# Kernel tuning notes

Measured on AMD Instinct MI355X. Metric: run time of the kernel, lower is better.

Reference implementation:

```python
"""Hybrid parallel-branch diffusion backbone trunk (DEPTH layers) over latent tokens with an un-noised context prefix.

Inputs:
  x      (BATCH, SEQ, D_MODEL)     noisy latent tokens (raster order over a grid of width GRID_W)
  c      (BATCH, D_MODEL)          per-sample conditioning vector (timestep + pooled condition)
  ctx    (BATCH, CTX_LEN, D_MODEL) context tokens (prefix of the same trunk)
  c_ctx  (D_MODEL,)                learned constant conditioning for context tokens
  per-layer weights stacked on a leading DEPTH axis.
Output:
  (BATCH, SEQ, D_MODEL) latent stream after DEPTH layers.

Each layer: sandwich-normed adaLN-modulated token-mixing sub-layer made of four parallel
branches (bidirectional multi-scale retention, 2-D Fourier mixing, chunked spatial-gating MLP,
short gated convolution) fed by one combined input projection, merged by per-channel sigmoid
gates and one output projection; then a sandwich-normed adaLN-modulated SwiGLU FFN.
"""
import jax, jax.numpy as jnp
from jax import lax

D_MODEL = 2048
BATCH = 8
SEQ = 4096
DEPTH = 4

CTX_LEN = 256
GRID_W = 64
MIX_W = 512
N_BRANCH = 4
GROUP_DIM = 128
N_GROUPS = MIX_W // GROUP_DIM
RET_CHUNK = 128
SGU_CHUNK = 128
CONV_W = 3
D_FF = -(-8 * D_MODEL // (3 * 256)) * 256
ROPE_BASE = 10000.0
RET_DECAY_EXP0 = 5
EPS = 1e-6

Q_OFF = 0
K_OFF = MIX_W
V_OFF = 2 * MIX_W
G_OFF = 3 * MIX_W
F_OFF = 4 * MIX_W
U_OFF = 5 * MIX_W
SC_OFF = 7 * MIX_W
GATE_OFF = 10 * MIX_W
IN_W = GATE_OFF + N_BRANCH * D_MODEL


def rmsnorm(x, g):
    xf = x.astype(jnp.float32)
    y = xf * lax.rsqrt(jnp.mean(xf * xf, axis=-1, keepdims=True) + EPS)
    return (y * g.astype(jnp.float32)).astype(x.dtype)


def group_rms(z):
    zf = z.astype(jnp.float32)
    return zf * lax.rsqrt(jnp.mean(zf * zf, axis=-1, keepdims=True) + EPS)


def modulate(h, shift, scale):
    return h * (1 + scale) + shift


def adaln(cond, w, b):
    m = jax.nn.silu(cond) @ w + b
    return jnp.split(m, 6, axis=-1)


def _rotate(x, pos):
    n = x.shape[-1]
    freqs = ROPE_BASE ** (-jnp.arange(0, n, 2, dtype=jnp.float32) / n)
    ang = pos.astype(jnp.float32)[:, None] * freqs[None, :]
    cos = jnp.cos(ang)[:, None, :].astype(x.dtype)
    sin = jnp.sin(ang)[:, None, :].astype(x.dtype)
    x1, x2 = x[..., : n // 2], x[..., n // 2:]
    return jnp.concatenate([x1 * cos - x2 * sin, x1 * sin + x2 * cos], axis=-1)


def rope_2d(x):
    L = x.shape[1]
    t = jnp.arange(L)
    h = x.shape[-1] // 2
    return jnp.concatenate([_rotate(x[..., :h], t // GRID_W), _rotate(x[..., h:], t % GRID_W)], axis=-1)


def retention_scan(q, k, v, log_g, s0):
    """Chunkwise-recurrent retention in the forward order. q,k,v (B,L,H,d) f32; log_g (H,); s0 (B,H,d,d)."""
    Bsz, L, H, d = q.shape
    C = RET_CHUNK
    n = L // C
    lg = log_g.astype(jnp.float32)
    qc = q.reshape(Bsz, n, C, H, d)
    kc = k.reshape(Bsz, n, C, H, d)
    vc = v.reshape(Bsz, n, C, H, d)
    i = jnp.arange(C, dtype=jnp.float32)
    rel = i[:, None] - i[None, :]
    decay = jnp.where(rel >= 0, jnp.exp(lg[:, None, None] * jnp.maximum(rel, 0.0)[None]), 0.0)
    scores = jnp.einsum('bnihd,bnjhd->bnhij', qc, kc) * decay[None, None]
    inner = jnp.einsum('bnhij,bnjhd->bnihd', scores, vc)
    k_w = jnp.exp(lg[None, :] * (C - 1 - i)[:, None])
    ds = jnp.einsum('bnjhd,bnjhe->nbhde', kc * k_w[None, None, :, :, None], vc)
    chunk_decay = jnp.exp(lg * C)[None, :, None, None]

    def step(s, ds_n):
        return chunk_decay * s + ds_n, s

    _, s_prev = lax.scan(step, s0.astype(jnp.float32), ds)
    q_w = jnp.exp(lg[None, :] * (i + 1)[:, None])
    cross = jnp.einsum('bnihd,nbhde->bnihe', qc * q_w[None, None, :, :, None], s_prev)
    return (inner + cross).reshape(Bsz, L, H, d)


def retention_state(k, v, log_g):
    """Final forward-order retention state after a whole sequence: sum_m gamma^(L-1-m) k_m v_m^T."""
    L = k.shape[1]
    lg = log_g.astype(jnp.float32)
    w = jnp.exp(lg[None, :] * (L - 1 - jnp.arange(L, dtype=jnp.float32))[:, None])
    return jnp.einsum('blhd,blhe->bhde', k * w[None, :, :, None], v)


def bidir_retention(q, k, v, log_g2, s0_f, s0_b):
    fwd = retention_scan(q, k, v, log_g2[0], s0_f)
    bwd = retention_scan(jnp.flip(q, 1), jnp.flip(k, 1), jnp.flip(v, 1), log_g2[1], s0_b)
    return fwd + jnp.flip(bwd, 1)


def ctx_states(kv, log_g2):
    Bsz, L, _ = kv.shape
    k = kv[..., :MIX_W].astype(jnp.float32).reshape(Bsz, L, N_GROUPS, GROUP_DIM) * GROUP_DIM ** -0.5
    v = kv[..., MIX_W:].astype(jnp.float32).reshape(Bsz, L, N_GROUPS, GROUP_DIM)
    s_f = retention_state(k, v, log_g2[0])
    s_b = retention_state(jnp.flip(k, 1), jnp.flip(v, 1), log_g2[1])
    return s_f, s_b


def fourier_mix(z):
    Bsz, L, _ = z.shape
    zg = z.astype(jnp.float32).reshape(Bsz, L, N_GROUPS, GROUP_DIM)
    y = jnp.fft.fftn(zg, axes=(1, 3), norm="ortho").real
    return y.reshape(Bsz, L, MIX_W).astype(z.dtype)


def spatial_gating(z, w_s, b_s):
    Bsz, L, _ = z.shape
    z = jax.nn.gelu(z)
    u, v = z[..., :MIX_W], z[..., MIX_W:]
    vg = v.astype(jnp.float32).reshape(Bsz, L // SGU_CHUNK, SGU_CHUNK, N_GROUPS, GROUP_DIM)
    mu = jnp.mean(vg, axis=-1, keepdims=True)
    var = jnp.mean(jnp.square(vg - mu), axis=-1, keepdims=True)
    vg = (vg - mu) * lax.rsqrt(var + EPS)
    s = jnp.einsum('bnpgc,gqp->bnqgc', vg, w_s.astype(jnp.float32)) \
        + jnp.transpose(b_s.astype(jnp.float32))[None, None, :, :, None]
    return (u.astype(jnp.float32) * s.reshape(Bsz, L, MIX_W)).astype(z.dtype)


def conv3(y, w):
    C = y.shape[-1]
    return lax.conv_general_dilated(y, w[:, None, :].astype(y.dtype), window_strides=(1,),
                                    padding=((CONV_W // 2, CONV_W // 2),),
                                    dimension_numbers=('NWC', 'WIO', 'NWC'), feature_group_count=C)


def short_conv_mix(z, w, is_latent):
    Bsz, L, _ = z.shape
    b, cg, xv = z[..., :MIX_W], z[..., MIX_W:2 * MIX_W], z[..., 2 * MIX_W:]
    y = cg * xv
    if is_latent:
        rows = L // GRID_W
        y = conv3(y.reshape(Bsz * rows, GRID_W, MIX_W), w).reshape(Bsz, L, MIX_W)
    else:
        y = conv3(y, w)
    return b * y


def token_mix(proj, log_g2, conv_w, sgu_w, sgu_b, w_branch, w_out, s0_f, s0_b, is_latent):
    Bsz, L, _ = proj.shape
    heads = lambda z: z.astype(jnp.float32).reshape(Bsz, L, N_GROUPS, GROUP_DIM)
    q = heads(proj[..., Q_OFF:Q_OFF + MIX_W])
    k = heads(proj[..., K_OFF:K_OFF + MIX_W]) * GROUP_DIM ** -0.5
    v = heads(proj[..., V_OFF:V_OFF + MIX_W])
    g = proj[..., G_OFF:G_OFF + MIX_W]
    if is_latent:
        q, k = rope_2d(q), rope_2d(k)
    ret = bidir_retention(q, k, v, log_g2, s0_f, s0_b)
    y_a = jax.nn.silu(g) * group_rms(ret).reshape(Bsz, L, MIX_W).astype(g.dtype)
    y_b = fourier_mix(proj[..., F_OFF:F_OFF + MIX_W])
    y_c = spatial_gating(proj[..., U_OFF:U_OFF + 2 * MIX_W], sgu_w, sgu_b)
    y_d = short_conv_mix(proj[..., SC_OFF:SC_OFF + 3 * MIX_W], conv_w, is_latent)
    branches = jnp.stack([y_a, y_b, y_c, y_d], axis=2).astype(proj.dtype)
    gates = jax.nn.sigmoid(proj[..., GATE_OFF:].reshape(Bsz, L, N_BRANCH, D_MODEL))
    merged = jnp.sum(gates * jnp.einsum('blnm,nmd->blnd', branches, w_branch), axis=2)
    return merged @ w_out


def swiglu(h, w1, w2):
    a = h @ w1
    return (jax.nn.silu(a[..., :D_FF]) * a[..., D_FF:]) @ w2


def setup_inputs(seed: int = 0) -> dict:
    key = jax.random.key(seed)
    ks = jax.random.split(key, 16)
    f32 = jnp.float32
    nrm = lambda k, s: jax.random.normal(k, s, f32)
    base_lg = jnp.log1p(-jnp.exp2(-(RET_DECAY_EXP0 + jnp.arange(N_GROUPS, dtype=f32))))
    return {
        "x": nrm(ks[0], (BATCH, SEQ, D_MODEL)),
        "c": nrm(ks[1], (BATCH, D_MODEL)),
        "ctx": nrm(ks[2], (BATCH, CTX_LEN, D_MODEL)),
        "c_ctx": nrm(ks[3], (D_MODEL,)),
        "ada_w": nrm(ks[4], (DEPTH, D_MODEL, 6 * D_MODEL)) * (0.5 * D_MODEL ** -0.5),
        "ada_b": nrm(ks[5], (DEPTH, 6 * D_MODEL)) * 0.01,
        "norm_g": 1.0 + 0.02 * nrm(ks[6], (DEPTH, 4, D_MODEL)),
        "w_in": nrm(ks[7], (DEPTH, D_MODEL, IN_W)) * D_MODEL ** -0.5,
        "ret_log_decay": base_lg[None, None, :] * (1.0 + 0.05 * nrm(ks[8], (DEPTH, 2, N_GROUPS))),
        "conv_w": nrm(ks[9], (DEPTH, CONV_W, MIX_W)) * CONV_W ** -0.5,
        "sgu_w": nrm(ks[10], (DEPTH, N_GROUPS, SGU_CHUNK, SGU_CHUNK)) * SGU_CHUNK ** -0.5,
        "sgu_b": 0.02 * nrm(ks[11], (DEPTH, N_GROUPS, SGU_CHUNK)),
        "w_branch": nrm(ks[12], (DEPTH, N_BRANCH, MIX_W, D_MODEL)) * MIX_W ** -0.5,
        "w_out": nrm(ks[13], (DEPTH, D_MODEL, D_MODEL)) * D_MODEL ** -0.5,
        "ffn_w_in": nrm(ks[14], (DEPTH, D_MODEL, 2 * D_FF)) * D_MODEL ** -0.5,
        "ffn_w_out": nrm(ks[15], (DEPTH, D_FF, D_MODEL)) * D_FF ** -0.5,
    }


def reference(x, c, ctx, c_ctx, ada_w, ada_b, norm_g, w_in, ret_log_decay, conv_w, sgu_w, sgu_b,
              w_branch, w_out, ffn_w_in, ffn_w_out):
    for l in range(DEPTH):
        last = l == DEPTH - 1
        sx1, cx1, gx1, sx2, cx2, gx2 = [m[:, None, :] for m in adaln(c, ada_w[l], ada_b[l])]
        sc1, cc1, gc1, sc2, cc2, gc2 = adaln(c_ctx, ada_w[l], ada_b[l])

        hc = modulate(rmsnorm(ctx, norm_g[l, 0]), sc1, cc1)
        if last:
            kv_c = hc @ w_in[l][:, K_OFF:V_OFF + MIX_W]
        else:
            proj_c = hc @ w_in[l]
            kv_c = proj_c[..., K_OFF:V_OFF + MIX_W]
        s_f, s_b = ctx_states(kv_c, ret_log_decay[l])

        hx = modulate(rmsnorm(x, norm_g[l, 0]), sx1, cx1)
        mix_x = token_mix(hx @ w_in[l], ret_log_decay[l], conv_w[l], sgu_w[l], sgu_b[l],
                          w_branch[l], w_out[l], s_f, s_b, True)
        x = x + gx1 * rmsnorm(mix_x, norm_g[l, 1])
        hx = modulate(rmsnorm(x, norm_g[l, 2]), sx2, cx2)
        x = x + gx2 * rmsnorm(swiglu(hx, ffn_w_in[l], ffn_w_out[l]), norm_g[l, 3])

        if not last:
            zero_s = jnp.zeros_like(s_f)
            mix_c = token_mix(proj_c, ret_log_decay[l], conv_w[l], sgu_w[l], sgu_b[l],
                              w_branch[l], w_out[l], zero_s, zero_s, False)
            ctx = ctx + gc1 * rmsnorm(mix_c, norm_g[l, 1])
            hc = modulate(rmsnorm(ctx, norm_g[l, 2]), sc2, cc2)
            ctx = ctx + gc2 * rmsnorm(swiglu(hc, ffn_w_in[l], ffn_w_out[l]), norm_g[l, 3])
    return x
```

## Files before the change

### kernel.hip

```cpp
#include <hip/hip_runtime.h>
#include <cstdio>
#include <cstdint>

#ifndef PROBE_REP
#define PROBE_REP 0
#endif
#ifndef MK_PER_PHASE_LAUNCH
#define MK_PER_PHASE_LAUNCH 0
#endif

namespace pg8 {
#define PG8_LAS __attribute__((address_space(3)))
typedef unsigned short bf16_t;
typedef short bf16x8 __attribute__((ext_vector_type(8)));
typedef float f32x4 __attribute__((ext_vector_type(4)));
typedef unsigned u32x4 __attribute__((ext_vector_type(4)));
typedef int i32x4 __attribute__((ext_vector_type(4)));
constexpr int BM = 256, BK = 64, HALF = 128, HTB = HALF * BK * 2, STAGE_BYTES = 8 * HTB, NXCD = 8, WGM = 8;

__host__ __device__ __forceinline__ int lds_byte(int r, int c) { const int st = (r >> 4) * 2 + (c >> 5), rr = r & 15, cc = c & 31, ob = rr * 64 + cc * 2; return st * 1024 + (ob ^ (((ob >> 9) & 1) << 5)); }
__host__ __device__ __forceinline__ void stage_rc(int b, int& R, int& C) { const int st = b / 1024, sb = b % 1024, swz = sb ^ (((sb >> 9) & 1) << 5); R = (st >> 1) * 16 + swz / 64; C = (st & 1) * 32 + (swz % 64) / 2; }
__host__ __device__ __forceinline__ int perm32(int rho) { const int n = rho >> 4, i = rho & 15; return 8 * (i >> 2) + 4 * n + (i & 3); }

struct Unit { int row0, col0, z, nt; const char* a; const char* b; };
// ... 445 lines not shown
            u32x4 gw[4][2];
#pragma unroll
            for (int m = 0; m < 4; ++m)
#pragma unroll
                for (int bj = 0; bj < 2; ++bj) gw[m][bj] = *(const u32x4*)(gbase + ((ai * 4 + m) * 2 + bj) * 512);
#pragma unroll
            for (int m = 0; m < 4; ++m)
#pragma unroll
                for (int bj = 0; bj < 2; ++bj) { const u32x4 g = gw[m][bj];
                    const f32x4 s0 = (f32x4){bflo(g.x), bfhi(g.x), bflo(g.y), bfhi(g.y)}, s1 = (f32x4){bflo(g.z), bfhi(g.z), bflo(g.w), bfhi(g.w)};
                    *(u32x4*)((char*)M + ablk(rowb + ai * 128 + m * 16, colb + bj * 128, DM)) = pack8(acc[ai][bj][m][0] * s0, acc[ai][bj][m][1] * s1); }
        }
        return false;
    }
};

template <int NN> struct TileSched {
    int nlat, ntot, cpn0, G, c, nt, ksplit, colbase, kstepB, kstepA; const char* A; const char* B; size_t at, bt;
    __device__ __forceinline__ void init(int cpn0_, int cnN, int G_, int c_, const void* A_, size_t at_, const void* B_, size_t bt_, int nt_, int ksplit_ = 1, int colbase_ = 0, int kstepB_ = 128, int kstepA_ = 128) {
        kstepA = kstepA_; kstepB = kstepB_; colbase = colbase_; nlat = 128 * NN; ntot = nlat + 8 * cnN * ksplit_; cpn0 = cpn0_; G = G_; c = c_; A = (const char*)A_; B = (const char*)B_; at = at_; bt = bt_; nt = nt_; ksplit = ksplit_; }
    __device__ __forceinline__ bool next(int i, Unit& u) const {
        const int L = i * G + c; if (L >= ntot) return false; int pm, pn; size_t koff = 0, koffB = 0; u.z = 0; u.nt = nt;
        if (L < nlat) pg8::map_tile<128, NN>(L, pm, pn);
        else if (ksplit == 1) { const int r = L - nlat; pm = 128 + (r & 7); pn = cpn0 + (r >> 3); }
        else { const int r = L - nlat, ks = r & 3, tl = r >> 2; pm = 128 + (tl & 7); pn = cpn0 + (tl >> 3); u.nt = nt >> 2; u.z = 1 + ks; koff = (size_t)ks * (nt >> 2) * kstepA; koffB = (size_t)ks * (nt >> 2) * kstepB; }
        u.row0 = pm * 256; u.col0 = colbase + pn * 256; u.a = A + (size_t)pm * at + koff; u.b = B + (size_t)pn * bt + koffB; return true; }
};
struct YSched {
    int nM, ntiles, G, c; const char* A; const char* B;
    __device__ __forceinline__ bool next(int i, Unit& u) const {
        const int j = i >> 2, n = i & 3, T = j * G + c; if (T >= ntiles) return false; int pm, pn;
        if (G == 256) { const int x = c & 7, lc = c >> 3; pn = lc & 7; pm = (j < 4) ? 32 * j + 4 * x + (lc >> 3) : 128 + x; }
        else { pn = T & 7; pm = T >> 3; }
        u.row0 = pm * 256; u.col0 = pn * 256; u.z = n; u.nt = MIXW / 64; u.a = A + ((size_t)n * RT * MIXW + (size_t)pm * 256 * MIXW) * 2; u.b = B + ((size_t)(n * DM + pn * 256) * MIXW) * 2; return true; }
};
struct DftSchedL {
    int G, c; const char* A; const char* B;
    __device__ __forceinline__ bool next(int i, Unit& u) const {
        const int L = i * G + c; if (L >= 256) return false;
        const int x = L & 7, li = L >> 3, pm = 4 * (x & 3) + (li & 3), bn = li >> 2, b = 4 * (x >> 2) + (bn >> 1), pn = bn & 1;
        u.row0 = b * SEQ + pm * 256; u.col0 = pn * 256; u.z = 0; u.nt = 4096 / 64; u.a = A + (size_t)pm * 256 * 4096 * 2; u.b = B + ((size_t)(b * 512 + pn * 256) * 4096) * 2; return true; }
};
struct DftSchedC {
    int G, c; const char* A; const char* B;
    __device__ __forceinline__ bool next(int i, Unit& u) const {
        const int L = i * G + c; if (L >= 16) return false; const int b = L >> 1, pn = L & 1;
        u.row0 = RL + b * CTXL; u.col0 = pn * 256; u.z = 0; u.nt = 512 / 64; u.a = A; u.b = B + ((size_t)(b * 512 + pn * 256) * 512) * 2; return true; }
};

struct Frame {
    LAS unsigned char* lds; int tid, lane, wave, G, c;
    unsigned char* ws; const float* in[16]; float* out;
};
__device__ __forceinline__ float wave_sum(float v) {
#pragma unroll
    for (int o = 1; o < 64; o <<= 1) v += __shfl_xor(v, o);
    return v;
}
__device__ __forceinline__ int chunk_row(int b, int ci) { return ci < 2 ? RL + b * CTXL + ci * 128 : b * SEQ + (ci - 2) * 128; }
__device__ __forceinline__ void decode_item(int it, bool lat_only, int& b, int& h, int& ci) {
    if (lat_only) { b = it >> 7; const int r = it & 127; h = r >> 5; ci = 2 + (r & 31); }
    else { b = it / 136; const int r = it % 136; h = r / NCH; ci = r % NCH; }
}

__device__ __forceinline__ int dst_row(int kind, int n) {
    if (kind == 0 && n < GATE_OFF) { int c = n; if (n < 2 * MIXW) { const int i = n & 127, hh = i >> 6, ii = i & 63, e = ii >> 5, j = ii & 31; c = (n & ~127) + 64 * hh + 2 * j + e; }
        return (c & ~255) + 128 * ((c >> 5) & 1) + 32 * ((c >> 6) & 3) + (c & 31); }
    if (kind == 0) {
        if (n >= GATE_OFF) { const int gc = n - GATE_OFF, gn = gc >> 11, d = gc & (DM - 1), pg = d >> 6, dl = d & 63, fq = 2 * ((dl >> 2) & 1) + ((dl >> 3) & 1);
            return GATE_OFF + 256 * pg + 128 * (gn >> 1) + 32 * (dl >> 4) + 8 * fq + 4 * (gn & 1) + (dl & 3); }
        return n; }
    if (kind == 3) return (n & ~255) + 128 * ((n >> 5) & 1) + 32 * ((n >> 6) & 3) + (n & 31);
    if (kind == 2) { if (n < DFF) return 256 * (n >> 7) + (n & 127); const int m = n - DFF; return 256 * (m >> 7) + 128 + (m & 127); }
    return n;
}
__device__ __forceinline__ size_t blk_off(int n, int kb, int kbytes) {
    const int q = n & 31, s = (n & ~31) + 16 * ((q >> 2) & 1) + 4 * (q >> 3) + (q & 3);
    return ((size_t)(s >> 4) * (kbytes >> 6) + (kb >> 6)) * 1024 + (s & 15) * 64 + (kb & 63);
}
__device__ __forceinline__ void cv_load_tile(const float* W, int N, int k0, int n0, LAS float* scr, int lane) {
// ... 148 lines not shown
            } else {
#pragma unroll
                for (int j = 0; j < 8; ++j) { const u32x2 yw = *(const u32x2*)(P.Y + (size_t)row * DM + j * 256 + 4 * F.lane); yv[j] = (f32x4){bflo(yw.x), bfhi(yw.x), bflo(yw.y), bfhi(yw.y)}; }
            }
#pragma unroll
            for (int j = 0; j < 8; ++j) ss += (yv[j][0] * yv[j][0] + yv[j][1] * yv[j][1]) + (yv[j][2] * yv[j][2] + yv[j][3] * yv[j][3]);
            const float rstd = __builtin_amdgcn_rsqf(wave_sum(ss) * (1.f / DM) + EPS);
#pragma unroll
            for (int j = 0; j < 8; ++j) { const f32x4 va = *(const LAS f32x4*)(V + j * 256 + 4 * F.lane);
                xv[j] += va * (yv[j] * rstd);
                if (xout) *(f32x4*)(xout + xo + j * 256 + 4 * F.lane) = xv[j]; }
        }
        if (P.lnext >= 0) {
            float ss = 0.f;
#pragma unroll
            for (int j = 0; j < 8; ++j) ss += (xv[j][0] * xv[j][0] + xv[j][1] * xv[j][1]) + (xv[j][2] * xv[j][2] + xv[j][3] * xv[j][3]);
            const float rstd = __builtin_amdgcn_rsqf(wave_sum(ss) * (1.f / DM) + EPS);
#pragma unroll
            for (int j = 0; j < 8; ++j) { const f32x4 vb = *(const LAS f32x4*)(V + DM + j * 256 + 4 * F.lane), vc = *(const LAS f32x4*)(V + 2 * DM + j * 256 + 4 * F.lane);
                const f32x4 h = xv[j] * rstd * vb + vc; u32x2 o; o.x = pk2(h[0], h[1]); o.y = pk2(h[2], h[3]);
                *(u32x2*)(P.HX + (size_t)row * DM + j * 256 + 4 * F.lane) = o;
                if (P.HX8) { unsigned w8 = 0u; w8 = __builtin_amdgcn_cvt_pk_fp8_f32(h[0], h[1], w8, false); w8 = __builtin_amdgcn_cvt_pk_fp8_f32(h[2], h[3], w8, true); *(unsigned*)(P.HX8 + (size_t)row * DM + j * 256 + 4 * F.lane) = w8; } }
        }
    }
}
__device__ __forceinline__ void row_pass(Frame& F, const RowPass& P) {
    for (int blk = F.c; blk < RL / 128; blk += F.G) row_block(F, P, blk * 128, 128, (blk * 128) / SEQ, P.xl_in, P.xl_out, 0);
    if (P.do_ctx) for (int blk = F.c; blk < RC / 8; blk += F.G) row_block(F, P, RL + blk * 8, 8, NB, P.xc_in, P.xc_out, RL);
    __syncthreads();
}

__device__ __forceinline__ void conv_body(Frame& F, int l, int nrows) {
    const bf16* P = (const bf16*)(F.ws + WS_PROJ); bf16* BR = (bf16*)(F.ws + WS_BUFB); const float* cw = F.in[9] + (size_t)l * 3 * MIXW;
    const int gt = F.c * NTHR + F.tid, NGT = F.G * NTHR;
    for (int idx = gt; idx < nrows * 64; idx += NGT) {
        const int r = idx >> 6, c8 = (idx & 63) * 8; bool hl, hr;
        if (r < RL) { const int col = r & 63; hl = col > 0; hr = col < 63; } else { const int t = (r - RL) & (CTXL - 1); hl = t > 0; hr = t < CTXL - 1; }
        const bf16* pr = P + (size_t)r * INW;
        float y[3][8];
#pragma unroll
        for (int k = 0; k < 3; ++k) { const bool ok = (k == 1) || (k == 0 ? hl : hr);
            if (ok) { const bf16* q = pr + (ptrdiff_t)(k - 1) * INW; const u32x4 cwd = *(const u32x4*)(q + SCC_OFF + c8), xw = *(const u32x4*)(q + SCX_OFF + c8);
                y[k][0] = bflo(cwd.x) * bflo(xw.x); y[k][1] = bfhi(cwd.x) * bfhi(xw.x); y[k][2] = bflo(cwd.y) * bflo(xw.y); y[k][3] = bfhi(cwd.y) * bfhi(xw.y);
                y[k][4] = bflo(cwd.z) * bflo(xw.z); y[k][5] = bfhi(cwd.z) * bfhi(xw.z); y[k][6] = bflo(cwd.w) * bflo(xw.w); y[k][7] = bfhi(cwd.w) * bfhi(xw.w); }
            else {
#pragma unroll
                for (int e = 0; e < 8; ++e) y[k][e] = 0.f; } }
        const u32x4 bw = *(const u32x4*)(pr + SCB_OFF + c8);
        const float bv[8] = {bflo(bw.x), bfhi(bw.x), bflo(bw.y), bfhi(bw.y), bflo(bw.z), bfhi(bw.z), bflo(bw.w), bfhi(bw.w)};
        float o[8];
#pragma unroll
        for (int e = 0; e < 8; ++e) o[e] = bv[e] * (cw[c8 + e] * y[0][e] + cw[MIXW + c8 + e] * y[1][e] + cw[2 * MIXW + c8 + e] * y[2][e]);
        u32x4 ow; ow.x = pk2(o[0], o[1]); ow.y = pk2(o[2], o[3]); ow.z = pk2(o[4], o[5]); ow.w = pk2(o[6], o[7]);
        *(u32x4*)(BR + (size_t)3 * RT * MIXW + (size_t)r * MIXW + c8) = ow;
    }
}
__device__ __forceinline__ void scan_body(Frame& F, int l) {
    const bf16* DS = (const bf16*)(F.ws + WS_BUFA); bf16* ST = (bf16*)(F.ws + WS_ST);
    const int gt = F.c * NTHR + F.tid, NGT = F.G * NTHR;
    for (int idx = gt; idx < NB * NGRP * 2 * (GD * GD / 4); idx += NGT) {
        const int e4 = (idx & (GD * GD / 4 - 1)) * 4, bhd = __builtin_amdgcn_readfirstlane(idx >> 12), dir = bhd & 1, h = (bhd >> 1) & 3;
        const float cd = __expf(F.in[8][(l * 2 + dir) * NGRP + h] * 128.f);
        const size_t base = (size_t)bhd * NCH * (GD * GD);
        f32x4 s = (f32x4){0.f, 0.f, 0.f, 0.f};
#pragma unroll
        for (int hb = 0; hb < 1; ++hb) {
            u32x2 dw[NCH];
#pragma unroll
            for (int k = 0; k < NCH; ++k) { const int st = k, ci = (dir == 0) ? st : (st < 2 ? 1 - st : NCH + 1 - st); dw[k] = *(const u32x2*)(DS + base + (size_t)ci * (GD * GD) + e4); }
#pragma unroll
            for (int k = 0; k < NCH; ++k) {
                const int st = k, ci = (dir == 0) ? st : (st < 2 ? 1 - st : NCH + 1 - st);
                u32x2 o; o.x = pk2(s[0], s[1]); o.y = pk2(s[2], s[3]); *(u32x2*)(ST + base + (size_t)ci * (GD * GD) + e4) = o;
                const f32x4 d = (f32x4){bflo(dw[k].x), bfhi(dw[k].x), bflo(dw[k].y), bfhi(dw[k].y)};
                s = s * cd + d;
            }
        }
    }
}

typedef short s16x4 __attribute__((ext_vector_type(4)));
typedef short bf16x8 __attribute__((ext_vector_type(8)));
__device__ __forceinline__ unsigned lds_addr(const LAS void* p) { return (unsigned)(size_t)p; }
template <int PITCH> __device__ __forceinline__ void load_tile_p(LAS bf16* dst, const bf16* src, size_t ld, int tid) {
#pragma unroll
    for (int i = 0; i < 4; ++i) { const int idx = tid + 512 * i, row = idx >> 4, ch = idx & 15;
        const u32x4 v = *(const u32x4*)(src + (size_t)row * ld + ch * 8); *(LAS u32x4*)(dst + row * PITCH + ch * 8) = v; }
}
// ... 51 lines not shown
    {
        const unsigned va = lds_addr(VS) + (unsigned)((4 * g + q4) * 288 + p4 * 8);
#pragma unroll
        for (int jb = 0; jb < 4; ++jb) { s16x4 lo[8], hi[8]; tr_frags8<16 * 288>(lo, hi, va + jb * 32 * 288);
#pragma unroll
            for (int e = 0; e < 8; ++e) o[e] = MFMA16(FRAG8(lo, hi, e), pf[jb], o[e]); }
        const unsigned sa = lds_addr(SF) + (unsigned)((8 * g + q4) * 288 + p4 * 8);
#pragma unroll
        for (int ks = 0; ks < 4; ++ks) { s16x4 lo[8], hi[8]; tr_frags8<4 * 288>(lo, hi, sa + ks * 32 * 288);
#pragma unroll
            for (int e = 0; e < 8; ++e) cf[e] = MFMA16(FRAG8(lo, hi, e), qf[ks], cf[e]); }
    }
    __syncthreads();
    {
        const unsigned sa = lds_addr(SB) + (unsigned)((8 * g + q4) * 288 + p4 * 8);
#pragma unroll
        for (int ks = 0; ks < 4; ++ks) { s16x4 lo[8], hi[8]; tr_frags8<4 * 288>(lo, hi, sa + ks * 32 * 288);
#pragma unroll
            for (int e = 0; e < 8; ++e) cb[e] = MFMA16(FRAG8(lo, hi, e), qf[ks], cb[e]); }
    }
    bf16* BR = (bf16*)(F.ws + WS_BUFB);
    {
        const int i = 16 * w + n; const float wf = __expf(lgf * (float)(i + 1)), wb = __expf(lgb * (float)(128 - i));
        float ss = 0.f;
#pragma unroll
        for (int e = 0; e < 8; ++e) { o[e] = o[e] + wf * cf[e] + wb * cb[e]; ss += (o[e][0] * o[e][0] + o[e][1] * o[e][1]) + (o[e][2] * o[e][2] + o[e][3] * o[e][3]); }
        ss += __shfl_xor(ss, 16); ss += __shfl_xor(ss, 32);
        const float rstd = __builtin_amdgcn_rsqf(ss * (1.f / GD) + EPS); const size_t row = (size_t)(row0 + i);
        u32x2 gw[8];
#pragma unroll
        for (int e = 0; e < 8; ++e) gw[e] = *(const u32x2*)(P + row * INW + G_OFF + h * GD + 16 * e + 4 * g);
#pragma unroll
        for (int e = 0; e < 8; ++e) { u32x2 ov; ov.x = pk2(bflo(gw[e].x) * o[e][0] * rstd, bfhi(gw[e].x) * o[e][1] * rstd); ov.y = pk2(bflo(gw[e].y) * o[e][2] * rstd, bfhi(gw[e].y) * o[e][3] * rstd);
            *(u32x2*)(BR + row * MIXW + h * GD + 16 * e + 4 * g) = ov; }
    }
}

constexpr int DFTM_LDS = 0, ZS_LDS = 69632;
__device__ __forceinline__ void chdft_stage_m(Frame& F) {
    const bf16* M = (const bf16*)(F.ws + WS_TAB + 65536); LAS bf16* MS = (LAS bf16*)(F.lds + DFTM_LDS);
    __syncthreads();
#pragma unroll
    for (int i = 0; i < 8; ++i) { const int idx = F.tid + 512 * i, row = idx >> 4, ch = idx & 15; *(LAS u32x4*)(MS + row * 136 + ch * 8) = *(const u32x4*)(M + row * GD + ch * 8); }
    __syncthreads();
}
constexpr int ZP_LDS = 69632, ZM_LDS = 69632 + 34816, SPC_LDS = 69632 + 2 * 34816;
__device__ __forceinline__ void chdft_ctx_item(Frame& F, int r) {
    const int b = r >> 3, g_ = (r >> 1) & 3, ci = r & 1;
    const bf16* P = (const bf16*)(F.ws + WS_PROJ); const int row0 = chunk_row(b, ci);
    LAS bf16* MS = (LAS bf16*)(F.lds + DFTM_LDS); LAS bf16* ZS = (LAS bf16*)(F.lds + ZS_LDS);
    int tid_ = F.tid; asm volatile("" : "+v"(tid_));
    __syncthreads();
    load_tile_p<136>(ZS, P + (size_t)row0 * INW + F_OFF + g_ * GD, INW, tid_);
    __syncthreads();
    const int lane = tid_ & 63, w = F.wave, g = lane >> 4, n = lane & 15;
    bf16x8 zf[4];
#pragma unroll
    for (int ks = 0; ks < 4; ++ks) zf[ks] = *(const LAS bf16x8*)(ZS + (16 * w + n) * 136 + 32 * ks + 8 * g);
    const int t0 = ci * 128, T = CTXL;
    bf16* Z = (bf16*)(F.ws + WS_ZCT) + (size_t)NB * 512 * 8192;
#pragma unroll
    for (int half = 0; half < 2; ++half) {
        f32x4 acc[8];
#pragma unroll
        for (int ct = 0; ct < 8; ++ct) { acc[ct] = (f32x4){0.f, 0.f, 0.f, 0.f};
#pragma unroll
            for (int ks = 0; ks < 4; ++ks) { const bf16x8 mf = *(const LAS bf16x8*)(MS + (128 * half + 16 * ct + n) * 136 + 32 * ks + 8 * g); acc[ct] = MFMA16(zf[ks], mf, acc[ct]); } }
// ... 86 lines not shown
    const int p = tid_ >> 2, qd = tid_ & 3;
    float x[32];
#pragma unroll
    for (int i = 0; i < 4; ++i) { const u32x4 w = R.v[i]; x[8 * i] = bflo(w.x); x[8 * i + 1] = bfhi(w.x); x[8 * i + 2] = bflo(w.y); x[8 * i + 3] = bfhi(w.y); x[8 * i + 4] = bflo(w.z); x[8 * i + 5] = bfhi(w.z); x[8 * i + 6] = bflo(w.w); x[8 * i + 7] = bfhi(w.w); }
    float s = 0.f;
#pragma unroll
    for (int i = 0; i < 32; ++i) s += x[i];
    s += __shfl_xor(s, 1); s += __shfl_xor(s, 2); const float mu = s * (1.f / GD); float q = 0.f;
#pragma unroll
    for (int i = 0; i < 32; ++i) { x[i] -= mu; q += x[i] * x[i]; }
    q += __shfl_xor(q, 1); q += __shfl_xor(q, 2); const float rstd = __builtin_amdgcn_rsqf(q * (1.f / GD) + EPS);
#pragma unroll
    for (int i = 0; i < 4; ++i) { u32x4 o; o.x = pk2(x[8 * i] * rstd, x[8 * i + 1] * rstd); o.y = pk2(x[8 * i + 2] * rstd, x[8 * i + 3] * rstd); o.z = pk2(x[8 * i + 4] * rstd, x[8 * i + 5] * rstd); o.w = pk2(x[8 * i + 6] * rstd, x[8 * i + 7] * rstd);
        *(LAS u32x4*)(VN + p * 144 + qd * 32 + 8 * i) = o; }
}
__device__ __forceinline__ void sgu_compute(Frame& F, int l, int it, bool lat_only, const u32x2 (&uw)[8]) {
    int b, g_, ci; sgu_decode(it, lat_only, b, g_, ci);
    int lane_ = F.lane; asm volatile("" : "+v"(lane_));
    LAS bf16* WSM = (LAS bf16*)F.lds; LAS bf16* VN = (LAS bf16*)(F.lds + 34816);
    const int lane = lane_, w = F.wave, g = lane >> 4, n = lane & 15, q4 = n >> 2, p4 = n & 3;
    f32x4 acc[8];
#pragma unroll
    for (int e = 0; e < 8; ++e) acc[e] = (f32x4){0.f, 0.f, 0.f, 0.f};
    const unsigned va = lds_addr(VN) + (unsigned)((8 * g + q4) * 288 + p4 * 8);
#pragma unroll
    for (int ks = 0; ks < 4; ++ks) { const bf16x8 wf = *(const LAS bf16x8*)(WSM + (16 * w + n) * 136 + 32 * ks + 8 * g);
        s16x4 lo[8], hi[8]; tr_frags8<4 * 288>(lo, hi, va + ks * 32 * 288);
#pragma unroll
        for (int e = 0; e < 8; ++e) acc[e] = MFMA16(FRAG8(lo, hi, e), wf, acc[e]); }
    bf16* BR = (bf16*)(F.ws + WS_BUFB);
    const int q = 16 * w + n; const float bs = F.in[11][(l * NGRP + g_) * GD + q]; const size_t row = (size_t)(chunk_row(b, ci) + q);
#pragma unroll
    for (int e = 0; e < 8; ++e) { u32x2 ov; ov.x = pk2(bflo(uw[e].x) * (acc[e][0] + bs), bfhi(uw[e].x) * (acc[e][1] + bs)); ov.y = pk2(bflo(uw[e].y) * (acc[e][2] + bs), bfhi(uw[e].y) * (acc[e][3] + bs));
        *(u32x2*)(BR + (size_t)2 * RT * MIXW + row * MIXW + g_ * GD + 16 * e + 4 * g) = ov; }
}
__device__ __forceinline__ void sgu_pipeline(Frame& F, int l, bool lat_only) {
    const int nit_all = lat_only ? 1024 : 1088;
    SguRegs R; int it = (F.c + 64) % F.G, wg = -1; if (it < nit_all) sgu_load(F, it, lat_only, R);
    while (it < nit_all) {
        __syncthreads();
        if ((it & 3) != wg) { wg = it & 3; sgu_stage_w(F, l, wg); }
        sgu_stage(F, R);
        u32x2 uw[8];
#pragma unroll
        for (int e = 0; e < 8; ++e) uw[e] = R.u[e];
        __syncthreads();
        const int nit = it + F.G; if (nit < nit_all) sgu_load(F, nit, lat_only, R);
        sgu_compute(F, l, it, lat_only, uw); it = nit;
    }
}
struct CdRegs { u32x4 a[4], m[4]; };
__device__ __forceinline__ void cd_load(Frame& F, int it, CdRegs& R) {
    const int b = it >> 6, g_ = (it >> 4) & 3, t0 = 128 * (it & 15);
    int tid_ = F.tid; asm volatile("" : "+v"(tid_));
    const bf16* P = (const bf16*)(F.ws + WS_PROJ) + (size_t)(b * SEQ) * INW + F_OFF + g_ * GD;
#pragma unroll
    for (int i = 0; i < 4; ++i) { const int idx = tid_ + 512 * i, row = idx >> 4, ch = idx & 15; const int t = t0 + row;
        R.a[i] = *(const u32x4*)(P + (size_t)t * INW + ch * 8);
        R.m[i] = (u32x4){0u, 0u, 0u, 0u}; if (t > 0) R.m[i] = *(const u32x4*)(P + (size_t)(SEQ - t) * INW + ch * 8); }
}
__device__ __forceinline__ void cd_stage(Frame& F, int it, const CdRegs& R) {
    const int b = it >> 6, g_ = (it >> 4) & 3, np = it & 15;
    int tid_ = F.tid; asm volatile("" : "+v"(tid_));
    LAS bf16* MS = (LAS bf16*)(F.lds + DFTM_LDS); LAS bf16* ZP = (LAS bf16*)(F.lds + ZP_LDS); LAS bf16* ZM = (LAS bf16*)(F.lds + ZM_LDS); LAS float* SPC = (LAS float*)(F.lds + SPC_LDS);
#pragma unroll
    for (int i = 0; i < 4; ++i) { const int idx = tid_ + 512 * i, row = idx >> 4, ch = idx & 15; const u32x4 a = R.a[i], m = R.m[i];
        u32x4 sp, sm;
// ... 83 lines not shown
    PH_END;
    if (PH_ON) REPS(0) { REP_SYNC(0); PH_TID; RowPass P{}; P.xl_in = F.in[0]; P.xc_in = F.in[2]; P.xl_out = nullptr; P.xc_out = nullptr; P.Y = nullptr; P.gy = nullptr; P.gate_off = 0;
        P.gx = normg + 0 * DM; P.shift_off = 0; P.scale_off = DM; P.lnext = 0; P.l = 0; P.do_ctx = true; P.HX = BUFA; P.HX8 = F.ws + WS_HX8; row_pass(F, P); }
    PH_END;

    for (int l = 0; l < DEPTH; ++l) {
        const bool last = (l == DEPTH - 1);
        if (PH_ON) REPS(1) { REP_SYNC(1); PH_TID;
            {
                pg8::Gemm g{DM, DM, DM}; TileSched<GATE_OFF / 256> S; S.init(last ? 2 : 0, last ? 4 : GATE_OFF / 256, F.G, F.c, BUFA, (size_t)256 * DM * 2, WIN, (size_t)256 * DM * 2, DM / 64);
                EpiProj E{PROJ, (const float*)(F.ws + WS_TAB), 1.f};
                pg8::gemm_phase<EpiProj, TileSched<GATE_OFF / 256>, true, true, false, false, true>(ring, g, S, E, F.wave); }
            {
                pg8::Gemm g{DM / 2, DM / 2, DM / 2}; TileSched<(INW - GATE_OFF) / 256> S; S.init(0, last ? 0 : (INW - GATE_OFF) / 256, F.G, F.c, F.ws + WS_HX8, (size_t)256 * DM, F.ws + WS_WIN + (size_t)GATE_OFF * DM * 2, (size_t)256 * DM, DM / 128, 1, GATE_OFF);
                EpiProj E{PROJ, (const float*)(F.ws + WS_TAB), 0.015625f};
                pg8::gemm_phase<EpiProj, TileSched<(INW - GATE_OFF) / 256>, true, true, false, true, true>(ring, g, S, E, F.wave); }
            if (l == 0 && F.G == 256 && F.c >= 160) convert_weights(F, 0, CV_WIN, CV_WIN + 4 * CV_BR1 + CV_WO, 160, 96); }
        PH_END;
        if (PH_ON) REPS(2) { REP_SYNC(2); PH_TID;
            const int nmix = last ? 1024 : 1088;
            (void)nmix;
            ds_pipeline(F, l);
            sgu_pipeline(F, l, last);
            chdft_stage_m(F);
            cd_pipeline(F);
            if (!last) for (int it = (F.c + 192) % F.G; it < 64; it += F.G) chdft_ctx_item(F, it);
            conv_body(F, l, last ? RL : RT);
            __syncthreads();
        }
        PH_END;
        if (PH_ON) REPS(3) { REP_SYNC(3); PH_TID;
            scan_body(F, l);
            if (!last) { pg8::Gemm g{512, 512, 512}; DftSchedC S{F.G, F.c, (const char*)(F.ws + WS_DFTC), (const char*)(F.ws + WS_ZCT + 64 * MiB)};
                EpiPlain E{BUFB + (size_t)RT * MIXW, MIXW, 0.005524271728019903f, nullptr};
                pg8::gemm_phase<EpiPlain, DftSchedC, false, true>(ring, g, S, E, F.wave); }
            { pg8::Gemm g{4096, 4096, 4096}; DftSchedL S{F.G, F.c, (const char*)(F.ws + WS_DFTL), (const char*)(F.ws + WS_ZCT)};
                EpiPlain E{BUFB + (size_t)RT * MIXW, MIXW, 0.001381067932004976f, nullptr};
                pg8::gemm_phase<EpiPlain, DftSchedL, false, true>(ring, g, S, E, F.wave); }
        }
        PH_END;
        if (PH_ON) REPS(4) { REP_SYNC(4); PH_TID; const int nmix = last ? 1024 : 1088; for (int it = (F.c + 192) % F.G; it < nmix; it += F.G) ret_item_mfma(F, l, it, last); __syncthreads(); }
        PH_END;
        if (PH_ON) REPS(5) { REP_SYNC(5); PH_TID; pg8::Gemm g{MIXW, MIXW, MIXW}; const int nM = last ? 128 : 136; YSched S{nM, nM * 8, F.G, F.c, (const char*)BUFB, (const char*)WBR};
            EpiMerge E{PROJ, BUFA};
            pg8::gemm_phase<EpiMerge, YSched, true, true, false, false, true>(ring, g, S, E, F.wave);
            if (!last && F.G == 256 && F.c >= 64) convert_weights(F, l + 1, 0, CV_WIN, 64, 192);
            if (l == 0 && F.G == 256 && F.c >= 64) convert_weights(F, 0, CV_WIN + 4 * CV_BR1 + CV_WO, CV_WIN + 4 * CV_BR1 + CV_WO + CV_W1, 64, 192); }
        PH_END;
        if (PH_ON) REPS(6) { REP_SYNC(6); PH_TID; pg8::Gemm g{DM, DM, DM}; TileSched<8> S; S.init(0, last ? 0 : 8, F.G, F.c, BUFA, (size_t)256 * DM * 2, WOUT, (size_t)256 * DM * 2, DM / 64, 4, 0, 2048, 2048);
            EpiPlainFL E{BUFB, DM, 1.f, (float*)(F.ws + WS_ZCT)};
            pg8::gemm_phase<EpiPlainFL, TileSched<8>, true, true, false, false, true, true>(ring, g, S, E, F.wave); }
        PH_END;
        if (PH_ON) { PH_TID; RowPass P{}; P.xl_in = (l == 0) ? F.in[0] : (const float*)F.out; P.xc_in = (l == 0) ? F.in[2] : (const float*)XC; P.xl_out = nullptr; P.xc_out = XC; P.Y = BUFB;
            P.gy = normg + (size_t)(l * 4 + 1) * DM; P.gate_off = 2 * DM; P.gx = normg + (size_t)(l * 4 + 2) * DM; P.shift_off = 3 * DM; P.scale_off = 4 * DM; P.lnext = l; P.l = l; P.do_ctx = !last; P.HX = BUFA; P.part = (const float*)(F.ws + WS_ZCT);
            row_pass(F, P); }
        PH_END;
        if (PH_ON) REPS(8) { REP_SYNC(8); PH_TID; pg8::Gemm g{DM, DM, DM}; TileSched<2 * DFF / 256> S; S.init(0, last ? 0 : 2 * DFF / 256, F.G, F.c, BUFA, (size_t)256 * DM * 2, W1, (size_t)256 * DM * 2, DM / 64);
            EpiSwiglu E{PROJ};
            pg8::gemm_phase<EpiSwiglu, TileSched<2 * DFF / 256>, true, true, false, false, true>(ring, g, S, E, F.wave);
            if (l == 0 && F.G == 256 && F.c >= 96) convert_weights(F, 0, CV_WIN + 4 * CV_BR1 + CV_WO + CV_W1, CV_TOTAL, 96, 160);
            if (!last && F.G == 256 && F.c >= 96) convert_weights(F, l + 1, CV_WIN, CV_WIN + 4 * CV_BR1 + CV_WO, 96, 160); }
        PH_END;
        if (PH_ON) REPS(9) { REP_SYNC(9); PH_TID; pg8::Gemm g{DFF, DFF, DFF}; TileSched<8> S; S.init(0, last ? 0 : 8, F.G, F.c, PROJ, (size_t)256 * DFF * 2, W2, (size_t)256 * DFF * 2, DFF / 64, 4, 0, 2048, 2048);
            EpiPlainFL E{BUFA, DM, 1.f, (float*)(F.ws + WS_ZCT)};
            pg8::gemm_phase<EpiPlainFL, TileSched<8>, true, true, false, false, true, true>(ring, g, S, E, F.wave); }
        PH_END;
        if (PH_ON) { PH_TID; RowPass P{}; P.xl_in = (l == 0) ? F.in[0] : (const float*)F.out; P.xc_in = XC; P.xl_out = F.out; P.xc_out = XC; P.Y = BUFA;
            P.Y0 = BUFB; P.gy0 = normg + (size_t)(l * 4 + 1) * DM; P.gate0_off = 2 * DM;
            P.gy = normg + (size_t)(l * 4 + 3) * DM; P.gate_off = 5 * DM; P.gx = last ? nullptr : normg + (size_t)((l + 1) * 4 + 0) * DM; P.shift_off = 0; P.scale_off = DM; P.lnext = last ? -1 : l + 1; P.l = l; P.do_ctx = !last; P.HX = BUFA; P.HX8 = F.ws + WS_HX8; P.part = (const float*)(F.ws + WS_ZCT);
            row_pass(F, P);
            if (!last) convert_weights(F, l + 1, F.G == 256 ? CV_WIN + 4 * CV_BR1 + CV_WO : 0, CV_TOTAL, 0, F.G); }
        if (!last) PH_END; else PH_END_LAST;
    }
#undef PH_ON
#undef PH_END
#undef PH_END_LAST
// ... 41 lines not shown
```

Before: 16.80 ms.

## Interleave branch outputs row-wise and software-pipeline the gated conv loads

Changes the branch-output buffer from four separate planar [RT x MIXW] slabs to one row-interleaved [RT x DM] layout, so each row holds all four branches side by side. The producers (retention, SGU, DFT GEMM epilogues, conv) and the merge GEMM's A-operand addressing are updated to match. The conv body is rewritten to hoist its weights into registers, prefetch the next item's inputs, and use branch-free masked vector math. The layout change is meant to give the merge GEMM more contiguous A reads. The risk is a wider row stride for the stores and a chance that one of the writers was not updated to the new layout.

Measured after the change: 16.67 ms (median of 3 runs). No clear change (-0.8%).

```diff
diff --git a/kernel.hip b/kernel.hip
--- a/kernel.hip
+++ b/kernel.hip
@@ -501,20 +501,20 @@
         const int j = i >> 2, n = i & 3, T = j * G + c; if (T >= ntiles) return false; int pm, pn;
         if (G == 256) { const int x = c & 7, lc = c >> 3; pn = lc & 7; pm = (j < 4) ? 32 * j + 4 * x + (lc >> 3) : 128 + x; }
         else { pn = T & 7; pm = T >> 3; }
-        u.row0 = pm * 256; u.col0 = pn * 256; u.z = n; u.nt = MIXW / 64; u.a = A + ((size_t)n * RT * MIXW + (size_t)pm * 256 * MIXW) * 2; u.b = B + ((size_t)(n * DM + pn * 256) * MIXW) * 2; return true; }
+        u.row0 = pm * 256; u.col0 = pn * 256; u.z = n; u.nt = MIXW / 64; u.a = A + ((size_t)pm * 256 * DM + n * MIXW) * 2; u.b = B + ((size_t)(n * DM + pn * 256) * MIXW) * 2; return true; }
 };
 struct DftSchedL {
     int G, c; const char* A; const char* B;
     __device__ __forceinline__ bool next(int i, Unit& u) const {
         const int L = i * G + c; if (L >= 256) return false;
         const int x = L & 7, li = L >> 3, pm = 4 * (x & 3) + (li & 3), bn = li >> 2, b = 4 * (x >> 2) + (bn >> 1), pn = bn & 1;
-        u.row0 = b * SEQ + pm * 256; u.col0 = pn * 256; u.z = 0; u.nt = 4096 / 64; u.a = A + (size_t)pm * 256 * 4096 * 2; u.b = B + ((size_t)(b * 512 + pn * 256) * 4096) * 2; return true; }
+        u.row0 = b * SEQ + pm * 256; u.col0 = MIXW + pn * 256; u.z = 0; u.nt = 4096 / 64; u.a = A + (size_t)pm * 256 * 4096 * 2; u.b = B + ((size_t)(b * 512 + pn * 256) * 4096) * 2; return true; }
 };
 struct DftSchedC {
     int G, c; const char* A; const char* B;
     __device__ __forceinline__ bool next(int i, Unit& u) const {
         const int L = i * G + c; if (L >= 16) return false; const int b = L >> 1, pn = L & 1;
-        u.row0 = RL + b * CTXL; u.col0 = pn * 256; u.z = 0; u.nt = 512 / 64; u.a = A; u.b = B + ((size_t)(b * 512 + pn * 256) * 512) * 2; return true; }
+        u.row0 = RL + b * CTXL; u.col0 = MIXW + pn * 256; u.z = 0; u.nt = 512 / 64; u.a = A; u.b = B + ((size_t)(b * 512 + pn * 256) * 512) * 2; return true; }
 };
 
 struct Frame {
@@ -729,28 +729,40 @@
 
 __device__ __forceinline__ void conv_body(Frame& F, int l, int nrows) {
     const bf16* P = (const bf16*)(F.ws + WS_PROJ); bf16* BR = (bf16*)(F.ws + WS_BUFB); const float* cw = F.in[9] + (size_t)l * 3 * MIXW;
-    const int gt = F.c * NTHR + F.tid, NGT = F.G * NTHR;
-    for (int idx = gt; idx < nrows * 64; idx += NGT) {
-        const int r = idx >> 6, c8 = (idx & 63) * 8; bool hl, hr;
+    const int gt = F.c * NTHR + F.tid, NGT = F.G * NTHR, N = nrows * 64;
+    const int c8 = (gt & 63) * 8;
+    f32x4 w[3][2];
+#pragma unroll
+    for (int k = 0; k < 3; ++k) { w[k][0] = *(const f32x4*)(cw + k * MIXW + c8); w[k][1] = *(const f32x4*)(cw + k * MIXW + c8 + 4); }
+#define CVL(id, C, X, Bw) do { const int r_ = (id) >> 6; bool l_, h_; \
+        if (r_ < RL) { const int col = r_ & 63; l_ = col > 0; h_ = col < 63; } else { const int t = (r_ - RL) & (CTXL - 1); l_ = t > 0; h_ = t < CTXL - 1; } \
+        const bf16* pr_ = P + (size_t)r_ * INW + c8; \
+        C[0] = *(const u32x4*)((l_ ? pr_ - INW : pr_) + SCC_OFF); X[0] = *(const u32x4*)((l_ ? pr_ - INW : pr_) + SCX_OFF); \
+        C[1] = *(const u32x4*)(pr_ + SCC_OFF); X[1] = *(const u32x4*)(pr_ + SCX_OFF); \
+        C[2] = *(const u32x4*)((h_ ? pr_ + INW : pr_) + SCC_OFF); X[2] = *(const u32x4*)((h_ ? pr_ + INW : pr_) + SCX_OFF); \
+        Bw = *(const u32x4*)(pr_ + SCB_OFF); } while (0)
+    u32x4 cn[3], xn[3], bn;
+#pragma unroll
+    for (int k = 0; k < 3; ++k) { cn[k] = (u32x4){0u, 0u, 0u, 0u}; xn[k] = cn[k]; }
+    bn = (u32x4){0u, 0u, 0u, 0u};
+    if (gt < N) CVL(gt, cn, xn, bn);
+    for (int idx = gt; idx < N; idx += NGT) {
+        const int r = idx >> 6; bool hl, hr;
         if (r < RL) { const int col = r & 63; hl = col > 0; hr = col < 63; } else { const int t = (r - RL) & (CTXL - 1); hl = t > 0; hr = t < CTXL - 1; }
-        const bf16* pr = P + (size_t)r * INW;
-        float y[3][8];
-#pragma unroll
-        for (int k = 0; k < 3; ++k) { const bool ok = (k == 1) || (k == 0 ? hl : hr);
-            if (ok) { const bf16* q = pr + (ptrdiff_t)(k - 1) * INW; const u32x4 cwd = *(const u32x4*)(q + SCC_OFF + c8), xw = *(const u32x4*)(q + SCX_OFF + c8);
-                y[k][0] = bflo(cwd.x) * bflo(xw.x); y[k][1] = bfhi(cwd.x) * bfhi(xw.x); y[k][2] = bflo(cwd.y) * bflo(xw.y); y[k][3] = bfhi(cwd.y) * bfhi(xw.y);
-                y[k][4] = bflo(cwd.z) * bflo(xw.z); y[k][5] = bfhi(cwd.z) * bfhi(xw.z); y[k][6] = bflo(cwd.w) * bflo(xw.w); y[k][7] = bfhi(cwd.w) * bfhi(xw.w); }
-            else {
-#pragma unroll
-                for (int e = 0; e < 8; ++e) y[k][e] = 0.f; } }
-        const u32x4 bw = *(const u32x4*)(pr + SCB_OFF + c8);
-        const float bv[8] = {bflo(bw.x), bfhi(bw.x), bflo(bw.y), bfhi(bw.y), bflo(bw.z), bfhi(bw.z), bflo(bw.w), bfhi(bw.w)};
-        float o[8];
-#pragma unroll
-        for (int e = 0; e < 8; ++e) o[e] = bv[e] * (cw[c8 + e] * y[0][e] + cw[MIXW + c8 + e] * y[1][e] + cw[2 * MIXW + c8 + e] * y[2][e]);
-        u32x4 ow; ow.x = pk2(o[0], o[1]); ow.y = pk2(o[2], o[3]); ow.z = pk2(o[4], o[5]); ow.w = pk2(o[6], o[7]);
-        *(u32x4*)(BR + (size_t)3 * RT * MIXW + (size_t)r * MIXW + c8) = ow;
-    }
+        u32x4 cv[3], xv[3]; const u32x4 b = bn;
+#pragma unroll
+        for (int k = 0; k < 3; ++k) { cv[k] = cn[k]; xv[k] = xn[k]; }
+        if (idx + NGT < N) CVL(idx + NGT, cn, xn, bn);
+        f32x4 a0 = (f32x4){0.f, 0.f, 0.f, 0.f}, a1 = a0;
+#pragma unroll
+        for (int k = 0; k < 3; ++k) { const bool ok = (k == 1) || (k == 0 ? hl : hr); const u32x4 c = cv[k], x = xv[k]; const float m = ok ? 1.f : 0.f;
+            const f32x4 y0 = (f32x4){bflo(c.x) * bflo(x.x), bfhi(c.x) * bfhi(x.x), bflo(c.y) * bflo(x.y), bfhi(c.y) * bfhi(x.y)}, y1 = (f32x4){bflo(c.z) * bflo(x.z), bfhi(c.z) * bfhi(x.z), bflo(c.w) * bflo(x.w), bfhi(c.w) * bfhi(x.w)};
+            a0 += w[k][0] * (y0 * m); a1 += w[k][1] * (y1 * m); }
+        const f32x4 o0 = (f32x4){bflo(b.x), bfhi(b.x), bflo(b.y), bfhi(b.y)} * a0, o1 = (f32x4){bflo(b.z), bfhi(b.z), bflo(b.w), bfhi(b.w)} * a1;
+        u32x4 ow; ow.x = pk2(o0[0], o0[1]); ow.y = pk2(o0[2], o0[3]); ow.z = pk2(o1[0], o1[1]); ow.w = pk2(o1[2], o1[3]);
+        *(u32x4*)(BR + (size_t)r * DM + 3 * MIXW + c8) = ow;
+    }
+#undef CVL
 }
 __device__ __forceinline__ void scan_body(Frame& F, int l) {
     const bf16* DS = (const bf16*)(F.ws + WS_BUFA); bf16* ST = (bf16*)(F.ws + WS_ST);
@@ -868,7 +880,7 @@
         for (int e = 0; e < 8; ++e) gw[e] = *(const u32x2*)(P + row * INW + G_OFF + h * GD + 16 * e + 4 * g);
 #pragma unroll
         for (int e = 0; e < 8; ++e) { u32x2 ov; ov.x = pk2(bflo(gw[e].x) * o[e][0] * rstd, bfhi(gw[e].x) * o[e][1] * rstd); ov.y = pk2(bflo(gw[e].y) * o[e][2] * rstd, bfhi(gw[e].y) * o[e][3] * rstd);
-            *(u32x2*)(BR + row * MIXW + h * GD + 16 * e + 4 * g) = ov; }
+            *(u32x2*)(BR + row * DM + h * GD + 16 * e + 4 * g) = ov; }
     }
 }
 
@@ -1021,7 +1033,7 @@
     const int q = 16 * w + n; const float bs = F.in[11][(l * NGRP + g_) * GD + q]; const size_t row = (size_t)(chunk_row(b, ci) + q);
 #pragma unroll
     for (int e = 0; e < 8; ++e) { u32x2 ov; ov.x = pk2(bflo(uw[e].x) * (acc[e][0] + bs), bfhi(uw[e].x) * (acc[e][1] + bs)); ov.y = pk2(bflo(uw[e].y) * (acc[e][2] + bs), bfhi(uw[e].y) * (acc[e][3] + bs));
-        *(u32x2*)(BR + (size_t)2 * RT * MIXW + row * MIXW + g_ * GD + 16 * e + 4 * g) = ov; }
+        *(u32x2*)(BR + row * DM + 2 * MIXW + g_ * GD + 16 * e + 4 * g) = ov; }
 }
 __device__ __forceinline__ void sgu_pipeline(Frame& F, int l, bool lat_only) {
     const int nit_all = lat_only ? 1024 : 1088;
@@ -1171,16 +1183,16 @@
         if (PH_ON) REPS(3) { REP_SYNC(3); PH_TID;
             scan_body(F, l);
             if (!last) { pg8::Gemm g{512, 512, 512}; DftSchedC S{F.G, F.c, (const char*)(F.ws + WS_DFTC), (const char*)(F.ws + WS_ZCT + 64 * MiB)};
-                EpiPlain E{BUFB + (size_t)RT * MIXW, MIXW, 0.005524271728019903f, nullptr};
+                EpiPlain E{BUFB, DM, 0.005524271728019903f, nullptr};
                 pg8::gemm_phase<EpiPlain, DftSchedC, false, true>(ring, g, S, E, F.wave); }
             { pg8::Gemm g{4096, 4096, 4096}; DftSchedL S{F.G, F.c, (const char*)(F.ws + WS_DFTL), (const char*)(F.ws + WS_ZCT)};
-                EpiPlain E{BUFB + (size_t)RT * MIXW, MIXW, 0.001381067932004976f, nullptr};
+                EpiPlain E{BUFB, DM, 0.001381067932004976f, nullptr};
                 pg8::gemm_phase<EpiPlain, DftSchedL, false, true>(ring, g, S, E, F.wave); }
         }
         PH_END;
         if (PH_ON) REPS(4) { REP_SYNC(4); PH_TID; const int nmix = last ? 1024 : 1088; for (int it = (F.c + 192) % F.G; it < nmix; it += F.G) ret_item_mfma(F, l, it, last); __syncthreads(); }
         PH_END;
-        if (PH_ON) REPS(5) { REP_SYNC(5); PH_TID; pg8::Gemm g{MIXW, MIXW, MIXW}; const int nM = last ? 128 : 136; YSched S{nM, nM * 8, F.G, F.c, (const char*)BUFB, (const char*)WBR};
+        if (PH_ON) REPS(5) { REP_SYNC(5); PH_TID; pg8::Gemm g{DM, MIXW, MIXW}; const int nM = last ? 128 : 136; YSched S{nM, nM * 8, F.G, F.c, (const char*)BUFB, (const char*)WBR};
             EpiMerge E{PROJ, BUFA};
             pg8::gemm_phase<EpiMerge, YSched, true, true, false, false, true>(ring, g, S, E, F.wave);
             if (!last && F.G == 256 && F.c >= 64) convert_weights(F, l + 1, 0, CV_WIN, 64, 192);
```
